# Optimization experiments

Measured on AMD Instinct MI355X. Metric: run time of the kernel, lower is better.

The kernel has to match this reference:

```python
"""Hybrid bidirectional encoder trunk with parallel head groups (Hymba-style), run for two request batches.

Each layer:
  h = RMSNorm(x)
  p = h @ W_in  (one combined projection whose columns are partitioned among three mixers)
    mixer A (short gated conv, D/4 channels):   gB * conv3_centred(gC * xA)
    mixer B (differential attention, D/2 width): (softmax(q1 k1^T) - lambda softmax(q2 k2^T)) v, sub-RMSNorm, *(1-lambda_init)
    mixer C (chunked spatial-gating MLP, D/4):   u * (W_s RMSNorm(v) + b) within 128-token chunks, per head group
  x = x + concat(A, B, C) @ W_out
  x = x + relu(RMSNorm(x) @ W_up)^2 @ W_down
Inputs:  x_prompt (BATCH, SEQ, D_MODEL), x_sample (DEC_BATCH, DEC_SEQ, D_MODEL), per-layer weights stacked on a leading DEPTH axis.
Outputs: (y_prompt (BATCH, SEQ, D_MODEL), y_sample (DEC_BATCH, DEC_SEQ, D_MODEL)).
"""
import math
import jax, jax.numpy as jnp
from jax import lax

D_MODEL = 2048
BATCH = 2
SEQ = 4096
DEPTH = 2
DEC_BATCH = 2
DEC_SEQ = 16384

CONV_CH = D_MODEL // 4
CONV_WIDTH = 3
ATT_HD = 64
ATT_VD = 2 * ATT_HD
ATT_WIDTH = D_MODEL // 2
ATT_HEADS = ATT_WIDTH // ATT_VD
ATT_QK = ATT_HEADS * 2 * ATT_HD
ROT_DIM = ATT_HD // 4
ROPE_THETA = 500000.0
Q_BLOCK = 128
MLP_WIDTH = D_MODEL // 4
CHUNK = 128
MLP_HD = 128
MLP_HEADS = MLP_WIDTH // MLP_HD
D_FF = 4 * D_MODEL
EPS = 1e-6
SPLIT_SIZES = (CONV_CH, CONV_CH, CONV_CH, ATT_QK, ATT_QK, ATT_WIDTH, MLP_WIDTH, MLP_WIDTH)
IN_WIDTH = 3 * CONV_CH + 2 * ATT_QK + ATT_WIDTH + 2 * MLP_WIDTH
MIX_WIDTH = CONV_CH + ATT_WIDTH + MLP_WIDTH


def rms_norm(x, g):
    xf = x.astype(jnp.float32)
    y = xf * lax.rsqrt(jnp.mean(xf * xf, axis=-1, keepdims=True) + EPS)
    return (y * g.astype(jnp.float32)).astype(x.dtype)


def rope_tables(s):
    inv = ROPE_THETA ** (-jnp.arange(0, ROT_DIM, 2, dtype=jnp.float32) / ROT_DIM)
    ang = jnp.arange(s, dtype=jnp.float32)[:, None] * inv[None, :]
    return jnp.cos(ang), jnp.sin(ang)


def apply_partial_rope(x, cos, sin):
    half = ROT_DIM // 2
    xf = x.astype(jnp.float32)
    x1 = xf[..., :half]
    x2 = xf[..., half:ROT_DIM]
    c = cos[None, :, None, None, :]
    s = sin[None, :, None, None, :]
    out = jnp.concatenate([x1 * c - x2 * s, x2 * c + x1 * s, xf[..., ROT_DIM:]], axis=-1)
    return out.astype(x.dtype)


def short_conv_mixer(xa, gb, gc, w_conv):
    z = gc * xa
    zp = jnp.pad(z, ((0, 0), (1, 1), (0, 0)))
    conv = w_conv[0] * zp[:, :-2] + w_conv[1] * zp[:, 1:-1] + w_conv[2] * zp[:, 2:]
    return gb * conv


def diff_attention(q, k, v, lam, g_subln, lambda_init):
    b, s = q.shape[0], q.shape[1]
    nb = s // Q_BLOCK
    qb = q.reshape(b, nb, Q_BLOCK, ATT_HEADS, 2, ATT_HD).swapaxes(0, 1)
    scale = ATT_HD ** -0.5

    def block(qblk):
        sc = jnp.einsum('bqhcd,bkhcd->bhcqk', qblk, k).astype(jnp.float32) * scale
        p = jax.nn.softmax(sc, axis=-1)
        a = p[:, :, 0] - lam * p[:, :, 1]
        return jnp.einsum('bhqk,bkhe->bqhe', a.astype(v.dtype), v)

    o = lax.map(block, qb)
    o = o.swapaxes(0, 1).reshape(b, s, ATT_HEADS, ATT_VD)
    o = rms_norm(o, g_subln) * (1.0 - lambda_init)
    return o.reshape(b, s, ATT_WIDTH)


def chunk_spatial_gating(u, v, w_s, b_s, g_v):
    b, s, _ = u.shape
    n = s // CHUNK
    vn = rms_norm(v.reshape(b, n, CHUNK, MLP_HEADS, MLP_HD), g_v)
    mixed = jnp.einsum('hqp,bnphd->bnqhd', w_s, vn) + b_s.T[None, None, :, :, None]
    return u * mixed.reshape(b, s, MLP_WIDTH)


def encoder_layer(x, l, cos, sin, norm1_g, w_in, conv_w, q_norm_g, k_norm_g,
                  lam_q1, lam_k1, lam_q2, lam_k2, subln_g, sgu_norm_g, sgu_w, sgu_b,
                  w_out, norm2_g, w_up, w_down):
    b, s, _ = x.shape
    h = rms_norm(x, norm1_g[l])
    proj = h @ w_in[l]
    points = []
    acc = 0
    for sz in SPLIT_SIZES[:-1]:
        acc += sz
        points.append(acc)
    a_x, a_b, a_c, q, k, v, c_u, c_v = jnp.split(proj, points, axis=-1)

    out_a = short_conv_mixer(a_x, a_b, a_c, conv_w[l])

    q = q.reshape(b, s, ATT_HEADS, 2, ATT_HD)
    k = k.reshape(b, s, ATT_HEADS, 2, ATT_HD)
    v = v.reshape(b, s, ATT_HEADS, ATT_VD)
    q = apply_partial_rope(rms_norm(q, q_norm_g[l]), cos, sin)
    k = apply_partial_rope(rms_norm(k, k_norm_g[l]), cos, sin)
    lambda_init = 0.8 - 0.6 * math.exp(-0.3 * l)
    lam = (jnp.exp(jnp.sum(lam_q1[l].astype(jnp.float32) * lam_k1[l].astype(jnp.float32)))
           - jnp.exp(jnp.sum(lam_q2[l].astype(jnp.float32) * lam_k2[l].astype(jnp.float32)))
           + lambda_init)
    out_b = diff_attention(q, k, v, lam, subln_g[l], lambda_init)

    out_c = chunk_spatial_gating(jax.nn.gelu(c_u), jax.nn.gelu(c_v), sgu_w[l], sgu_b[l], sgu_norm_g[l])

    mixed = jnp.concatenate([out_a, out_b, out_c], axis=-1)
    x = x + mixed @ w_out[l]

    h2 = rms_norm(x, norm2_g[l])
    x = x + jnp.square(jax.nn.relu(h2 @ w_up[l])) @ w_down[l]
    return x


def run_trunk(x, norm1_g, w_in, conv_w, q_norm_g, k_norm_g, lam_q1, lam_k1, lam_q2, lam_k2,
              subln_g, sgu_norm_g, sgu_w, sgu_b, w_out, norm2_g, w_up, w_down):
    cos, sin = rope_tables(x.shape[1])
    for l in range(DEPTH):
        x = encoder_layer(x, l, cos, sin, norm1_g, w_in, conv_w, q_norm_g, k_norm_g,
                          lam_q1, lam_k1, lam_q2, lam_k2, subln_g, sgu_norm_g, sgu_w, sgu_b,
                          w_out, norm2_g, w_up, w_down)
    return x


def setup_inputs(seed: int = 0) -> dict:
    key = jax.random.key(seed)
    ks = jax.random.split(key, 20)
    f32 = jnp.float32

    def nrm(k, shape, scale):
        return jax.random.normal(k, shape, f32) * scale

    def gain(k, shape):
        return 1.0 + 0.02 * jax.random.normal(k, shape, f32)

    return {
        "x_prompt": nrm(ks[0], (BATCH, SEQ, D_MODEL), 1.0),
        "x_sample": nrm(ks[1], (DEC_BATCH, DEC_SEQ, D_MODEL), 1.0),
        "norm1_g": gain(ks[2], (DEPTH, D_MODEL)),
        "w_in": nrm(ks[3], (DEPTH, D_MODEL, IN_WIDTH), D_MODEL ** -0.5),
        "conv_w": nrm(ks[4], (DEPTH, CONV_WIDTH, CONV_CH), CONV_WIDTH ** -0.5),
        "q_norm_g": gain(ks[5], (DEPTH, ATT_HD)),
        "k_norm_g": gain(ks[6], (DEPTH, ATT_HD)),
        "lam_q1": nrm(ks[7], (DEPTH, ATT_HD), 0.1),
        "lam_k1": nrm(ks[8], (DEPTH, ATT_HD), 0.1),
        "lam_q2": nrm(ks[9], (DEPTH, ATT_HD), 0.1),
        "lam_k2": nrm(ks[10], (DEPTH, ATT_HD), 0.1),
        "subln_g": gain(ks[11], (DEPTH, ATT_VD)),
        "sgu_norm_g": gain(ks[12], (DEPTH, MLP_HD)),
        "sgu_w": nrm(ks[13], (DEPTH, MLP_HEADS, CHUNK, CHUNK), CHUNK ** -0.5),
        "sgu_b": 1.0 + nrm(ks[14], (DEPTH, MLP_HEADS, CHUNK), 0.01),
        "w_out": nrm(ks[15], (DEPTH, MIX_WIDTH, D_MODEL), MIX_WIDTH ** -0.5),
        "norm2_g": gain(ks[16], (DEPTH, D_MODEL)),
        "w_up": nrm(ks[17], (DEPTH, D_MODEL, D_FF), D_MODEL ** -0.5),
        "w_down": nrm(ks[18], (DEPTH, D_FF, D_MODEL), D_FF ** -0.5),
    }


def reference(x_prompt, x_sample, norm1_g, w_in, conv_w, q_norm_g, k_norm_g, lam_q1, lam_k1,
              lam_q2, lam_k2, subln_g, sgu_norm_g, sgu_w, sgu_b, w_out, norm2_g, w_up, w_down):
    y_prompt = run_trunk(x_prompt, norm1_g, w_in, conv_w, q_norm_g, k_norm_g, lam_q1, lam_k1,
                         lam_q2, lam_k2, subln_g, sgu_norm_g, sgu_w, sgu_b, w_out, norm2_g,
                         w_up, w_down)
    y_sample = run_trunk(x_sample, norm1_g, w_in, conv_w, q_norm_g, k_norm_g, lam_q1, lam_k1,
                         lam_q2, lam_k2, subln_g, sgu_norm_g, sgu_w, sgu_b, w_out, norm2_g,
                         w_up, w_down)
    return (y_prompt, y_sample)
```

## Files before the change

### kernel.hip

```cpp
#include <hip/hip_runtime.h>
#include <hip/hip_cooperative_groups.h>
#include <hip/hip_bf16.h>
#include <cstdio>
#include <cstdint>
namespace cg = cooperative_groups;
namespace pg8 {
#define PG8_LAS __attribute__((address_space(3)))
typedef unsigned short bf16_t;
typedef short bf16x8 __attribute__((ext_vector_type(8)));
typedef float f32x4 __attribute__((ext_vector_type(4)));
typedef unsigned u32x4 __attribute__((ext_vector_type(4)));
constexpr int BM = 256, BK = 64, HALF = 128, HTB = HALF * BK * 2  , STAGE_BYTES = 8 * HTB, NXCD = 8, WGM = 8;

__host__ __device__ __forceinline__ int lds_byte(int r, int c) { const int st = (r >> 4) * 2 + (c >> 5), rr = r & 15, cc = c & 31, ob = rr * 64 + cc * 2; return st * 1024 + (ob ^ (((ob >> 9) & 1) << 5)); }
__host__ __device__ __forceinline__ void stage_rc(int b, int& R, int& C) { const int st = b / 1024, sb = b % 1024, swz = sb ^ (((sb >> 9) & 1) << 5); R = (st >> 1) * 16 + swz / 64; C = (st & 1) * 32 + (swz % 64) / 2; }
__host__ __device__ __forceinline__ int perm32(int rho) { const int n = rho >> 4, i = rho & 15; return 8 * (i >> 2) + 4 * n + (i & 3); }

struct Unit { int pm, pn; };
struct Gemm { const bf16_t* A; const bf16_t* Bt; int M, N, K, lda, ldb; };

struct StaticOrder {
    int nM, nN, nwg, G, c;
    __host__ __device__ void init(int M, int N, int G_, int c_) { nM = M / BM; nN = N / BM; nwg = nM * nN; G = G_; c = c_; }
    __host__ __device__ bool next(int i, Unit& u) const {
// ... 184 lines not shown
#ifndef PROBE_REP_ATT
#define PROBE_REP_ATT 1
#endif
#ifndef PROBE_REP_UP
#define PROBE_REP_UP 1
#endif
#ifndef PROBE_XSYNC
#define PROBE_XSYNC 0
#endif
#ifndef PROBE_REP_MISC
#define PROBE_REP_MISC 1
#endif
#ifndef PROBE_REP_WIN
#define PROBE_REP_WIN 1
#endif
#ifndef PHM
#define PHM 127
#endif
#ifndef MK_SINGLE
#define MK_SINGLE 1
#endif
constexpr int DM = 2048, MP = 8192, M_ALL = 40960, SEQ_P = 4096, SEQ_S = 16384, INW = 5632, DFF = 8192, NLAYER = 2;
constexpr int OFF_AX = 0, OFF_AB = 512, OFF_AC = 1024, OFF_Q = 1536, OFF_K = 2560, OFF_V = 3584, OFF_CU = 4608, OFF_CV = 5120;
constexpr int MIX_A = 0, MIX_B = 512, MIX_C = 1536;
constexpr float EPS = 1e-6f;
constexpr float C2 = 0.18033688011112042f;
constexpr size_t MiB = 1u << 20;
constexpr int LDH = DFF + 128;
constexpr size_t WS_WT = 1 * MiB, WT_LAYER = 96 * MiB, WT_IN = 0, WT_OUT = 22 * MiB, WT_UP = 30 * MiB, WT_DN = 62 * MiB;
constexpr size_t WS_XN = 194 * MiB, WS_H = 356 * MiB, WS_PROJ = 356 * MiB, WS_MIX = 796 * MiB, WS_END = 1008 * MiB;
static_assert(WT_DN + (size_t)DM * LDH * 2 <= WT_LAYER && WS_WT + 2 * WT_LAYER <= WS_XN && WS_XN + (size_t)M_ALL * DM * 2 <= WS_H && WS_PROJ + (size_t)M_ALL * INW * 2 <= WS_MIX && WS_MIX + (size_t)M_ALL * DM * 2 <= WS_END && WS_H + (size_t)M_ALL * LDH * 2 <= WS_END, "ws map");
constexpr int NWAVES = 8, LDS_BYTES = 147456;

typedef unsigned short bf16;
typedef unsigned v4u __attribute__((ext_vector_type(4)));
typedef unsigned v2u __attribute__((ext_vector_type(2)));
typedef float f32x4 __attribute__((ext_vector_type(4)));
#define DI __device__ __forceinline__

DI unsigned pk2(float lo, float hi) { return pg8::cvt_pk_bf16(lo, hi); }
DI float bflo(unsigned u) { return __uint_as_float(u << 16); }
DI float bfhi(unsigned u) { return __uint_as_float(u & 0xffff0000u); }
DI float wave_sum(float v) {
#pragma unroll
    for (int o = 1; o < 64; o <<= 1) v += __shfl_xor(v, o);
    return v;
}
DI float wave_max(float v) {
#pragma unroll
    for (int o = 1; o < 64; o <<= 1) v = fmaxf(v, __shfl_xor(v, o));
    return v;
}
DI float gelu_tanh(float x) {
    const float z = x * (0.7978845608028654f + 0.035677408136300125f * x * x);
    const float e = __builtin_amdgcn_exp2f(-2.8853900817779268f * z);
    return x * __builtin_amdgcn_rcpf(1.0f + e);
}

DI void transpose_item(const float* W, int K, int N, bf16* WT, int ldt, const float* gain, float* scr, int item, int lane) {
    const int nblk = N / 32, kb = item / nblk, nb = item % nblk, k0 = 64 * kb, n0 = 32 * nb;
#pragma unroll 32
    for (int i = 0; i < 32; ++i) { const int kk = 2 * i + (lane >> 5); scr[kk * 33 + (lane & 31)] = W[(size_t)(k0 + kk) * N + n0 + (lane & 31)] * (gain ? gain[k0 + kk] : 1.0f); }
    asm volatile("s_waitcnt lgkmcnt(0)" ::: "memory");
    const int c = lane & 7;
#pragma unroll
    for (int j = 0; j < 4; ++j) { const int n = (lane >> 3) + 8 * j; const float* s = scr + (8 * c) * 33 + n;
        v4u o; o.x = pk2(s[0 * 33], s[1 * 33]); o.y = pk2(s[2 * 33], s[3 * 33]); o.z = pk2(s[4 * 33], s[5 * 33]); o.w = pk2(s[6 * 33], s[7 * 33]);
        *(v4u*)(WT + (size_t)(n0 + n) * ldt + k0 + 8 * c) = o; }
    asm volatile("s_waitcnt lgkmcnt(0)" ::: "memory");
}
DI void xb_row(const float* xrow, bf16* orow, float* ssp, int lane) {
    const f32x4* xr = (const f32x4*)xrow + lane;
    f32x4 v[8]; float s = 0.f;
#pragma unroll
    for (int j = 0; j < 8; ++j) { v[j] = xr[64 * j]; s += (v[j].x * v[j].x + v[j].y * v[j].y) + (v[j].z * v[j].z + v[j].w * v[j].w); }
    s = wave_sum(s);
    if (lane == 0) *ssp = s;
    v2u* o8 = (v2u*)orow + lane;
#pragma unroll
    for (int j = 0; j < 8; ++j) { v2u w; w.x = pk2(v[j].x, v[j].y); w.y = pk2(v[j].z, v[j].w); o8[64 * j] = w; }
}

__constant__ double ROPE_INV[8] = {1.0, 0.19392274474868576, 0.03760603093086393, 0.007292664737217109, 0.001414213562373095, 0.0002742481756762073, 5.318295896944988e-05, 1.031338537721246e-05};
DI void qk_row(bf16* P, int row, int pos, const float* qg, const float* kg, int lane) {
    bf16* p = P + (size_t)row * INW + OFF_Q + lane * 32;
    v4u raw[4];
#pragma unroll
    for (int i = 0; i < 4; ++i) raw[i] = *(const v4u*)(p + 8 * i);
    float x[32];
#pragma unroll
    for (int i = 0; i < 4; ++i) { x[8 * i + 0] = bflo(raw[i].x); x[8 * i + 1] = bfhi(raw[i].x); x[8 * i + 2] = bflo(raw[i].y); x[8 * i + 3] = bfhi(raw[i].y);
        x[8 * i + 4] = bflo(raw[i].z); x[8 * i + 5] = bfhi(raw[i].z); x[8 * i + 6] = bflo(raw[i].w); x[8 * i + 7] = bfhi(raw[i].w); }
    float ss = 0.f;
#pragma unroll
    for (int i = 0; i < 32; ++i) ss += x[i] * x[i];
    ss += __shfl_xor(ss, 1);
    const float rstd = 1.0f / sqrtf(ss * (1.f / 64.f) + EPS);
    const bool isq = lane < 32; const int half = lane & 1;
    const float* g = (isq ? qg : kg) + half * 32;
#pragma unroll
    for (int i = 0; i < 8; ++i) { const f32x4 gg = *(const f32x4*)(g + 4 * i); x[4 * i] *= rstd * gg.x; x[4 * i + 1] *= rstd * gg.y; x[4 * i + 2] *= rstd * gg.z; x[4 * i + 3] *= rstd * gg.w; }
    const double t = (double)pos * ROPE_INV[lane & 7] * 0.15915494309189535;
    const float fr = (float)(t - rint(t));
    const float cs = __builtin_amdgcn_cosf(fr), sn = __builtin_amdgcn_sinf(fr);
#pragma unroll
    for (int i = 0; i < 8; ++i) { const float c = __shfl(cs, i), s = __shfl(sn, i);
        if (half == 0) { const float a = x[i], b = x[i + 8]; x[i] = a * c - b * s; x[i + 8] = b * c + a * s; } }
    const float sc = isq ? C2 : 1.0f;
#pragma unroll
    for (int i = 0; i < 4; ++i) { v4u w; w.x = pk2(x[8 * i] * sc, x[8 * i + 1] * sc); w.y = pk2(x[8 * i + 2] * sc, x[8 * i + 3] * sc); w.z = pk2(x[8 * i + 4] * sc, x[8 * i + 5] * sc); w.w = pk2(x[8 * i + 6] * sc, x[8 * i + 7] * sc);
        *(v4u*)(p + 8 * i) = w; }
}
DI void unpack8(const v4u r, float* x) { x[0] = bflo(r.x); x[1] = bfhi(r.x); x[2] = bflo(r.y); x[3] = bfhi(r.y); x[4] = bflo(r.z); x[5] = bfhi(r.z); x[6] = bflo(r.w); x[7] = bfhi(r.w); }
DI void conv_row(const bf16* P, bf16* MIX, int row, int pos, int S, const float* cw, int lane) {
    const bf16* p = P + (size_t)row * INW + lane * 8;
    const v4u z4 = {0u, 0u, 0u, 0u};
    const v4u xa0 = *(const v4u*)(p + OFF_AX), gc0 = *(const v4u*)(p + OFF_AC), gb0 = *(const v4u*)(p + OFF_AB);
    const v4u xam = pos > 0 ? *(const v4u*)(p - INW + OFF_AX) : z4, gcm = pos > 0 ? *(const v4u*)(p - INW + OFF_AC) : z4;
    const v4u xap = pos < S - 1 ? *(const v4u*)(p + INW + OFF_AX) : z4, gcp = pos < S - 1 ? *(const v4u*)(p + INW + OFF_AC) : z4;
    float a0[8], c0[8], b0[8], am[8], cm[8], ap[8], cp[8];
    unpack8(xa0, a0); unpack8(gc0, c0); unpack8(gb0, b0); unpack8(xam, am); unpack8(gcm, cm); unpack8(xap, ap); unpack8(gcp, cp);
    float w0[8], w1[8], w2[8];
#pragma unroll
    for (int i = 0; i < 2; ++i) { const f32x4 a = *(const f32x4*)(cw + lane * 8 + 4 * i), b = *(const f32x4*)(cw + 512 + lane * 8 + 4 * i), c = *(const f32x4*)(cw + 1024 + lane * 8 + 4 * i);
        w0[4 * i] = a.x; w0[4 * i + 1] = a.y; w0[4 * i + 2] = a.z; w0[4 * i + 3] = a.w; w1[4 * i] = b.x; w1[4 * i + 1] = b.y; w1[4 * i + 2] = b.z; w1[4 * i + 3] = b.w;
        w2[4 * i] = c.x; w2[4 * i + 1] = c.y; w2[4 * i + 2] = c.z; w2[4 * i + 3] = c.w; }
    float o[8];
#pragma unroll
    for (int j = 0; j < 8; ++j) o[j] = b0[j] * (w0[j] * (cm[j] * am[j]) + w1[j] * (c0[j] * a0[j]) + w2[j] * (cp[j] * ap[j]));
    v4u w; w.x = pk2(o[0], o[1]); w.y = pk2(o[2], o[3]); w.z = pk2(o[4], o[5]); w.w = pk2(o[6], o[7]);
    *(v4u*)(MIX + (size_t)row * DM + MIX_A + lane * 8) = w;
}

namespace att {
using bf16x8 = __attribute__((ext_vector_type(8))) short;
using s16x4  = __attribute__((ext_vector_type(4))) short;
using f32x16 = __attribute__((ext_vector_type(16))) float;
using u32x4  = __attribute__((ext_vector_type(4))) unsigned;
constexpr int KVBLK = 64;
constexpr int SHM_V = 16384, SHM_K = 16384, SCR_OFF = 133120;
#define KSWZ(row, colB) ((row) * 256 + ((colB) ^ (((row) & 15) << 4)))
#define SBAR() __builtin_amdgcn_sched_barrier(0)
DI int crow(int r, int hi) { return (r & 3) + 8 * (r >> 2) + 4 * hi; }
DI unsigned cvtpk(float lo, float hi) { unsigned r; asm volatile("v_cvt_pk_bf16_f32 %0, %1, %2" : "=v"(r) : "v"(lo), "v"(hi)); return r; }
DI int v_st(int k, int c) { const int kk = (k & ~0xC) | ((k & 4) << 1) | ((k & 8) >> 1); return ((kk >> 3) * 4 + (c >> 5)) * 512 + ((kk & 7) * 32 + (c & 31)) * 2; }
DI int v_rd_base(int lane) { return ((lane & 3) << 3) | (((lane >> 2) & 3) << 6) | (((lane >> 4) & 1) << 5) | (((lane >> 5) & 1) << 8); }
constexpr int v_rd_off(int d0, int ks, int half) { return d0 * 512 + ks * 4096 + half * 2048; }
template <int OFF> DI s16x4 tr_read(int vb) { s16x4 r; asm volatile("ds_read_b64_tr_b16 %0, %1 offset:%2" : "=&v"(r) : "v"(vb), "i"(OFF) : "memory"); return r; }
template <int D0> DI void pv_one(f32x16& od, int vb, bf16x8 pa0, bf16x8 pa1, bf16x8 pa2, bf16x8 pa3) {
  const s16x4 l0 = tr_read<v_rd_off(D0, 0, 0)>(vb), h0 = tr_read<v_rd_off(D0, 0, 1)>(vb), l1 = tr_read<v_rd_off(D0, 1, 0)>(vb), h1 = tr_read<v_rd_off(D0, 1, 1)>(vb);
  const s16x4 l2 = tr_read<v_rd_off(D0, 2, 0)>(vb), h2 = tr_read<v_rd_off(D0, 2, 1)>(vb), l3 = tr_read<v_rd_off(D0, 3, 0)>(vb), h3 = tr_read<v_rd_off(D0, 3, 1)>(vb);
  asm volatile("s_waitcnt lgkmcnt(0)" ::: "memory"); SBAR();
#define PK(L, H) (bf16x8){L[0], L[1], L[2], L[3], H[0], H[1], H[2], H[3]}
  od = __builtin_amdgcn_mfma_f32_32x32x16_bf16(pa0, PK(l0, h0), od, 0, 0, 0);
  od = __builtin_amdgcn_mfma_f32_32x32x16_bf16(pa1, PK(l1, h1), od, 0, 0, 0);
  od = __builtin_amdgcn_mfma_f32_32x32x16_bf16(pa2, PK(l2, h2), od, 0, 0, 0);
  od = __builtin_amdgcn_mfma_f32_32x32x16_bf16(pa3, PK(l3, h3), od, 0, 0, 0);
#undef PK
}
DI void pv_d0(f32x16* o, int vb, bf16x8 pa0, bf16x8 pa1, bf16x8 pa2, bf16x8 pa3) {
  pv_one<0>(o[0], vb, pa0, pa1, pa2, pa3); pv_one<1>(o[1], vb, pa0, pa1, pa2, pa3); pv_one<2>(o[2], vb, pa0, pa1, pa2, pa3); pv_one<3>(o[3], vb, pa0, pa1, pa2, pa3);
}
template <bool SHIFT> DI void qkt(f32x16& p0, f32x16& p1, const char* Ks, const bf16x8* qr, int r32, int hi, int c, float negmb) {
  if constexpr (SHIFT) {
#pragma unroll
    for (int r = 0; r < 16; ++r) { p0[r] = negmb; p1[r] = negmb; }
  } else { p0 = f32x16{}; p1 = f32x16{}; }
#pragma unroll
  for (int d0 = 0; d0 < 4; ++d0) { const int cb = (c * 64 + d0 * 16 + hi * 8) * 2;
    const bf16x8 b0 = *reinterpret_cast<const bf16x8*>(Ks + KSWZ(r32, cb));
    const bf16x8 b1 = *reinterpret_cast<const bf16x8*>(Ks + KSWZ(32 + r32, cb));
    p0 = __builtin_amdgcn_mfma_f32_32x32x16_bf16(b0, qr[d0], p0, 0, 0, 0);
    p1 = __builtin_amdgcn_mfma_f32_32x32x16_bf16(b1, qr[d0], p1, 0, 0, 0); }
}
DI void expA(f32x16& p0) {
#pragma unroll
  for (int r = 0; r < 16; ++r) p0[r] = __builtin_amdgcn_exp2f(p0[r]);
}
DI void finishSM(f32x16& p0, f32x16& p1, float& l_reg, bf16x8& pa0, bf16x8& pa1, bf16x8& pa2, bf16x8& pa3) {
#pragma unroll
  for (int r = 0; r < 16; ++r) p1[r] = __builtin_amdgcn_exp2f(p1[r]);
  float ps = 0.f;
#pragma unroll
  for (int r = 0; r < 16; ++r) ps += p0[r];
#pragma unroll
  for (int r = 0; r < 16; ++r) ps += p1[r];
  l_reg += ps;
#define PK4(P, BASE, OUT) do { unsigned a0 = cvtpk(P[BASE + 0], P[BASE + 1]), a1 = cvtpk(P[BASE + 2], P[BASE + 3]);   \
    unsigned b0 = cvtpk(P[BASE + 4], P[BASE + 5]), b1 = cvtpk(P[BASE + 6], P[BASE + 7]);                              \
    auto r0 = __builtin_amdgcn_permlane32_swap(a0, b0, false, false); auto r1 = __builtin_amdgcn_permlane32_swap(a1, b1, false, false); \
    u32x4 w = {r0[0], r1[0], r0[1], r1[1]}; OUT = *reinterpret_cast<bf16x8*>(&w); } while (0)
  PK4(p0, 0, pa0); PK4(p0, 8, pa1); PK4(p1, 0, pa2); PK4(p1, 8, pa3);
#undef PK4
}
DI unsigned cvtpk2(float lo, float hi) { typedef float f2_t __attribute__((ext_vector_type(2))); typedef __bf16 b2_t __attribute__((ext_vector_type(2))); f2_t v = {lo, hi}; b2_t b = __builtin_convertvector(v, b2_t); return __builtin_bit_cast(unsigned, b); }
template <int I> DI void vrd(s16x4& l, s16x4& h, int vb) { constexpr int ks = I >> 2, d0 = I & 3; l = tr_read<v_rd_off(d0, ks, 0)>(vb); h = tr_read<v_rd_off(d0, ks, 1)>(vb); }
#define TIEWAIT(N, L, H) asm volatile("s_waitcnt lgkmcnt(" #N ")" : "+v"(L), "+v"(H))
#define PK4B(P, BASE, OUT) do { unsigned a0 = cvtpk2(P[BASE + 0], P[BASE + 1]), a1 = cvtpk2(P[BASE + 2], P[BASE + 3]);   \
    unsigned b0 = cvtpk2(P[BASE + 4], P[BASE + 5]), b1 = cvtpk2(P[BASE + 6], P[BASE + 7]);                              \
    auto r0 = __builtin_amdgcn_permlane32_swap(a0, b0, false, false); auto r1 = __builtin_amdgcn_permlane32_swap(a1, b1, false, false); \
    u32x4 w = {r0[0], r1[0], r0[1], r1[1]}; OUT = *reinterpret_cast<bf16x8*>(&w); } while (0)
#define PKV(L, H) (bf16x8){L[0], L[1], L[2], L[3], H[0], H[1], H[2], H[3]}
#define PVSTEP(i, N, PA, SL, SH, NL, NH) do { TIEWAIT(N, SL, SH); o[(i) & 3] = __builtin_amdgcn_mfma_f32_32x32x16_bf16(PA, PKV(SL, SH), o[(i) & 3], 0, 0, 0); \
    if constexpr ((i) + 3 < 16) vrd<((i) + 3 < 16 ? (i) + 3 : 15)>(NL, NH, vb); } while (0)
DI void finish_pv(f32x16& p0, f32x16& p1, float& l_reg, f32x16* o, int vb) {
  s16x4 l0, h0, l1, h1, l2, h2, l3, h3;
  vrd<0>(l0, h0, vb); vrd<1>(l1, h1, vb); vrd<2>(l2, h2, vb);
  bf16x8 pa0, pa1, pa2, pa3;
  PK4B(p0, 0, pa0); PK4B(p0, 8, pa1);
  PVSTEP(0, 4, pa0, l0, h0, l3, h3); PVSTEP(1, 4, pa0, l1, h1, l0, h0); PVSTEP(2, 4, pa0, l2, h2, l1, h1); PVSTEP(3, 4, pa0, l3, h3, l2, h2);
  PVSTEP(4, 4, pa1, l0, h0, l3, h3); PVSTEP(5, 4, pa1, l1, h1, l0, h0); PVSTEP(6, 4, pa1, l2, h2, l1, h1); PVSTEP(7, 4, pa1, l3, h3, l2, h2);
  PK4B(p1, 0, pa2); PK4B(p1, 8, pa3);
  PVSTEP(8, 4, pa2, l0, h0, l3, h3); PVSTEP(9, 4, pa2, l1, h1, l0, h0); PVSTEP(10, 4, pa2, l2, h2, l1, h1); PVSTEP(11, 4, pa2, l3, h3, l2, h2);
  PVSTEP(12, 4, pa3, l0, h0, l3, h3); PVSTEP(13, 4, pa3, l1, h1, l0, h0); PVSTEP(14, 2, pa3, l2, h2, l1, h1); PVSTEP(15, 0, pa3, l3, h3, l2, h2);
  float ps = 0.f;
#pragma unroll
  for (int r = 0; r < 16; ++r) ps += p0[r];
#pragma unroll
  for (int r = 0; r < 16; ++r) ps += p1[r];
  l_reg += ps;
}
DI void glds16(const void* gsrc, unsigned lds_dst) { unsigned keep;
  asm volatile("s_mov_b32 %0, m0\n\ts_mov_b32 m0, %2\n\ts_nop 0\n\tglobal_load_lds_dwordx4 %1, off\n\ts_mov_b32 m0, %0" : "=&s"(keep) : "v"(gsrc), "s"(lds_dst) : "memory"); }
#define WAIT_BAR(N) asm volatile("s_waitcnt vmcnt(" #N ") lgkmcnt(0)\n\ts_barrier" ::: "memory")
template <bool SHIFT> DI void attn_unit(const bf16* __restrict__ Qb, const bf16* __restrict__ Kh, const bf16* __restrict__ Vh, bf16* __restrict__ Ob, int seq, char* lds,
                  float negmb, float lam, const float* __restrict__ gsub, float post) {
  int tid = threadIdx.x; asm volatile("" : "+v"(tid));
  const int lane = tid & 63, r32 = lane & 31, hi = lane >> 5; const int wid = __builtin_amdgcn_readfirstlane(tid >> 6), c = wid >> 2, wq = wid & 3;
  char* K_ring = lds; char* V_ring = lds + 3 * SHM_K;
  float* wsf = (float*)(lds + SCR_OFF) + wid * 64;
  const unsigned lds0 = (unsigned)(uintptr_t)lds;
  float l_reg = 0.f; f32x16 o[4] = {}; bf16x8 qr[4];
  const bf16* Qw = Qb + (size_t)(wq * 32 + r32) * INW + c * 64 + hi * 8;
#pragma unroll
  for (int d0 = 0; d0 < 4; ++d0) qr[d0] = *reinterpret_cast<const bf16x8*>(Qw + d0 * 16);
  const bf16* ksrc0; const bf16* ksrc1; const bf16* vsrc0; const bf16* vsrc1;
  { const int row0 = 8 * wid + (lane >> 4), row1 = row0 + 4, cp = lane & 15;
    ksrc0 = Kh + (size_t)row0 * INW + ((cp ^ (row0 & 15)) << 3); ksrc1 = Kh + (size_t)row1 * INW + ((cp ^ (row1 & 15)) << 3);
    const int kk = 8 * wid + ((lane & 31) >> 2), kkey = (kk & ~0xC) | ((kk & 4) << 1) | ((kk & 8) >> 1), cc = (lane >> 5) * 32 + (lane & 3) * 8;
    vsrc0 = Vh + (size_t)kkey * INW + cc; vsrc1 = vsrc0 + 64; }
  const unsigned kdst = lds0 + (unsigned)wid * 2048u, vdst = lds0 + 3u * SHM_K + (unsigned)wid * 2048u;
#define DMA_K(t, slot) do { const size_t to_ = (size_t)(t) * (KVBLK * INW); const unsigned d_ = (unsigned)__builtin_amdgcn_readfirstlane(kdst + (unsigned)(slot)); glds16(ksrc0 + to_, d_); glds16(ksrc1 + to_, d_ + 1024u); } while (0)
#define DMA_V(t, slot) do { const size_t to_ = (size_t)(t) * (KVBLK * INW); const unsigned d_ = (unsigned)__builtin_amdgcn_readfirstlane(vdst + (unsigned)(slot)); glds16(vsrc0 + to_, d_); glds16(vsrc1 + to_, d_ + 1024u); } while (0)
  const int vb0 = (int)(lds0 + 3u * SHM_K) + v_rd_base(lane);
  f32x16 pA0, pA1, pB0, pB1; const int NT = seq / KVBLK;
  int s0 = 0, s1 = SHM_K, s2 = 2 * SHM_K;
#define ROT() do { const int t_ = s0; s0 = s1; s1 = s2; s2 = t_; } while (0)
  DMA_K(0, 0); DMA_K(1, SHM_K); DMA_V(0, 0);
  WAIT_BAR(4);
  DMA_K(2, 2 * SHM_K); DMA_V(1, SHM_K);
  qkt<SHIFT>(pA0, pA1, K_ring, qr, r32, hi, c, negmb); expA(pA0); expA(pA1);
#define ITER(CUR0, CUR1, PRV0, PRV1, j) do { \
    WAIT_BAR(4); \
    { const int tk_ = ((j) + 2 < NT) ? (j) + 2 : NT - 1, tv_ = ((j) + 1 < NT) ? (j) + 1 : NT - 1; DMA_K(tk_, s0); DMA_V(tv_, s2); } \
    SBAR(); qkt<SHIFT>(CUR0, CUR1, K_ring + s1, qr, r32, hi, c, negmb); \
    finish_pv(PRV0, PRV1, l_reg, o, vb0 + s0); expA(CUR0); expA(CUR1); \
    ROT(); } while (0)
  for (int j = 1; j + 1 < NT; j += 2) {
    ITER(pB0, pB1, pA0, pA1, j);
    ITER(pA0, pA1, pB0, pB1, j + 1);
  }
  ITER(pB0, pB1, pA0, pA1, NT - 1);
  WAIT_BAR(0);
  finish_pv(pB0, pB1, l_reg, o, vb0 + s0);
#undef ITER
#undef ROT
#undef DMA_K
#undef DMA_V
  int lane_e = lane; asm volatile("" : "+v"(lane_e));
  {
  const int lane = lane_e, r32 = lane & 31, hi = lane >> 5;
  { auto rr = __builtin_amdgcn_permlane32_swap(__float_as_uint(l_reg), __float_as_uint(l_reg), false, false); l_reg = __uint_as_float(rr[0]) + __uint_as_float(rr[1]); }
  if (hi == 0) wsf[r32] = l_reg;
  asm volatile("s_waitcnt lgkmcnt(0)" ::: "memory");
  __syncthreads();
  float* XY = (float*)lds + (c == 0 ? 16384 : 0) + wq * 4096;
#pragma unroll
  for (int r = 0; r < 16; ++r) { const float rl = __builtin_amdgcn_rcpf(wsf[crow(r, hi)]);
#pragma unroll
    for (int d0 = 0; d0 < 4; ++d0) XY[(d0 * 16 + r) * 64 + lane] = o[d0][r] * rl; }
  }
  __syncthreads();
  { int tid2 = threadIdx.x; asm volatile("" : "+v"(tid2));
    const int ch = tid2 & 15; const f32x4 g0 = *(const f32x4*)(gsub + ch * 8), g1 = *(const f32x4*)(gsub + ch * 8 + 4);
#pragma unroll
    for (int j = 0; j < 4; ++j) {
      const int row = (tid2 >> 4) + 32 * j, rr = row & 31;
      const int fi = (row >> 5) * 4096 + ((ch >> 2) * 16 + (rr & 3) + 4 * (rr >> 3)) * 64 + ((rr >> 2) & 1) * 32 + (ch & 3) * 8;
      const float* xp_ = (const float*)lds + fi;
      const f32x4 x0 = *(const f32x4*)(xp_), x1 = *(const f32x4*)(xp_ + 4), y0 = *(const f32x4*)(xp_ + 16384), y1 = *(const f32x4*)(xp_ + 16384 + 4);
      const f32x4 d0v = y0 - x0 * lam, d1v = y1 - x1 * lam;
      float ss = (d0v[0] * d0v[0] + d0v[1] * d0v[1]) + (d0v[2] * d0v[2] + d0v[3] * d0v[3]) + (d1v[0] * d1v[0] + d1v[1] * d1v[1]) + (d1v[2] * d1v[2] + d1v[3] * d1v[3]);
      ss += __shfl_xor(ss, 1); ss += __shfl_xor(ss, 2); ss += __shfl_xor(ss, 4); ss += __shfl_xor(ss, 8);
      const float rs = post / sqrtf(ss * (1.f / 128.f) + EPS);
      const f32x4 e0 = d0v * g0 * rs, e1 = d1v * g1 * rs;
      v4u w; w.x = pk2(e0[0], e0[1]); w.y = pk2(e0[2], e0[3]); w.z = pk2(e1[0], e1[1]); w.w = pk2(e1[2], e1[3]);
      *(v4u*)(Ob + (size_t)row * DM + ch * 8) = w; }
  }
  __syncthreads();
}
#undef SBAR
}

DI void sgu_unit(const bf16* P, bf16* MIX, int chunk, int hd, const float* Ws, const float* bs, const float* gv, char* lds) {
    using att::bf16x8; using att::f32x16;
    int tid = threadIdx.x; asm volatile("" : "+v"(tid));
    const int wid = tid >> 6, lane = tid & 63, r32 = lane & 31, hi = lane >> 5;
    bf16* vnT = (bf16*)lds;
    { const int p = tid >> 2, qtr = tid & 3; const bf16* src = P + (size_t)(chunk * 128 + p) * INW + OFF_CV + hd * 128 + qtr * 32;
      v4u raw[4];
#pragma unroll
      for (int i = 0; i < 4; ++i) raw[i] = *(const v4u*)(src + 8 * i);
      float x[32];
#pragma unroll
      for (int i = 0; i < 4; ++i) unpack8(raw[i], x + 8 * i);
      float ss = 0.f;
#pragma unroll
      for (int i = 0; i < 32; ++i) { x[i] = gelu_tanh(x[i]); ss += x[i] * x[i]; }
      ss += __shfl_xor(ss, 1); ss += __shfl_xor(ss, 2);
      const float rstd = 1.0f / sqrtf(ss * (1.f / 128.f) + EPS);
#pragma unroll
      for (int i = 0; i < 32; ++i) { const float v = x[i] * rstd * gv[qtr * 32 + i]; vnT[(qtr * 32 + i) * 136 + p] = (bf16)(pk2(v, 0.f) & 0xffffu); }
    }
    __syncthreads();
    const int qb = wid >> 1;
    bf16x8 a[8];
#pragma unroll
    for (int ks = 0; ks < 8; ++ks) { const float* w = Ws + (size_t)(32 * qb + r32) * 128 + 16 * ks + 8 * hi; const f32x4 w0 = *(const f32x4*)w, w1 = *(const f32x4*)(w + 4);
        att::u32x4 u = {pk2(w0.x, w0.y), pk2(w0.z, w0.w), pk2(w1.x, w1.y), pk2(w1.z, w1.w)}; a[ks] = *reinterpret_cast<bf16x8*>(&u); }
#pragma unroll
    for (int dd = 0; dd < 2; ++dd) { const int db = 2 * (wid & 1) + dd;
// ... 47 lines not shown
        __builtin_amdgcn_s_sleep(1);
        if ((++sp & 255u) == 0u) { if (xb_ld(&bar[XB_TMO])) break; if (sp > XB_SPIN_CAP) { atomicAdd(&bar[XB_TMO], 1u); break; } }
    }
    nloc = mine > 0u ? mine : 1u; nx = cnt > 0u ? cnt : 1u;
}

__device__ __forceinline__ void xcd_barrier(const XcdBarrier& b) {
    asm volatile("s_waitcnt vmcnt(0)" ::: "memory");
    __syncthreads();
    if (threadIdx.x == 0) {
        unsigned* bar = b.bar;
        __builtin_amdgcn_s_waitcnt(0);
        unsigned nloc = b.st[0], nx = b.st[1];
        if (nloc == 0u) { xcd_barrier_complete(bar, b.x, nloc, nx); b.st[0] = nloc; b.st[1] = nx; }
        const unsigned old = xb_add(&bar[XB_XSUB(b.x)], 1u);
        const unsigned gen = old / nloc;
        if (old + 1u == (gen + 1u) * nloc) {
            __builtin_amdgcn_fence(__ATOMIC_RELEASE, "agent");
            asm volatile("s_waitcnt vmcnt(0)" ::: "memory");
            const unsigned og = xb_add(&bar[XB_TOP], 1u);
            const unsigned tg = og / nx;
            if (og + 1u == (tg + 1u) * nx) xb_add(&bar[XB_TOPGEN], 1u);
            else XB_SPIN(xb_ld(&bar[XB_TOPGEN]) == tg, bar);
            __builtin_amdgcn_fence(__ATOMIC_ACQUIRE, "agent");
            xb_add(&bar[XB_XGEN(b.x)], 1u);
            asm volatile("s_waitcnt vmcnt(0)" ::: "memory");
        } else {
            XB_SPIN(xb_ld(&bar[XB_XGEN(b.x)]) == gen, bar);
            __builtin_amdgcn_fence(__ATOMIC_ACQUIRE, "agent");
            asm volatile("s_waitcnt vmcnt(0)" ::: "memory");
        }
    }
    __syncthreads();
}

struct Args { const float* in[19]; float* out; unsigned char* ws; int ph_lo, ph_hi; };
constexpr int N_PHASES = 1 + 6 * NLAYER;

__global__ void __launch_bounds__(NWAVES * 64, 2) mk_fwd(Args args) {
    extern __shared__ __attribute__((aligned(16))) unsigned char lds[];
    cg::grid_group grid = cg::this_grid();
    const int G = gridDim.x; const int bx = blockIdx.x; const int vcu = (G % 8 == 0) ? (bx % 8) * (G / 8) + bx / 8 : bx;
    const int NGW = G * NWAVES;
    unsigned char* ws = args.ws;
    const float* xp = args.in[0]; const float* xs = args.in[1];
    float* out = args.out;
    bf16* XN = (bf16*)(ws + WS_XN); bf16* PROJ = (bf16*)(ws + WS_PROJ); bf16* MIX = (bf16*)(ws + WS_MIX); bf16* HB = (bf16*)(ws + WS_H);

    volatile LAS unsigned* MISC = (volatile LAS unsigned*)((LAS unsigned char*)lds + 131072 + 320);
    if (threadIdx.x < 32) MISC[threadIdx.x] = 0u;
    __syncthreads();
    const XcdBarrier bar = xcd_barrier_post((unsigned*)ws, MISC + 8);
    for (int ph = args.ph_lo; ph < args.ph_hi; ++ph) {
        int tid = threadIdx.x; asm volatile("" : "+v"(tid));
        const int lane = tid & 63, wave = __builtin_amdgcn_readfirstlane(tid >> 6), gw = vcu * NWAVES + wave;
        const int l = (ph - 1) / 6, k = (ph == 0) ? -1 : ((ph - 1) % 6);
        float* const RS = (float*)(ws + 65536);
        const unsigned char* wl = ws + WS_WT + (size_t)(l < 0 ? 0 : l) * WT_LAYER;
        if (ph == 0) {
#if PHM & 1
            for (int rep = 0; rep < PROBE_REP_MISC; ++rep) {
            float* scr = (float*)(lds + wave * 16384);
            constexpr int I_IN = 32 * 176, I_OUT = 32 * 64, I_UP = 32 * 256, I_DN = 128 * 64, I_L = I_IN + I_OUT + I_UP + I_DN;
            for (int it = gw; it < NLAYER * I_L; it += NGW) {
                const int ll = it / I_L; int r = it % I_L; unsigned char* wb = ws + WS_WT + (size_t)ll * WT_LAYER;
                if (r < I_IN) { transpose_item(args.in[3] + (size_t)ll * DM * INW, DM, INW, (bf16*)(wb + WT_IN), DM, args.in[2] + ll * DM, scr, r, lane); continue; } r -= I_IN;
                if (r < I_OUT) { transpose_item(args.in[15] + (size_t)ll * DM * DM, DM, DM, (bf16*)(wb + WT_OUT), DM, nullptr, scr, r, lane); continue; } r -= I_OUT;
                if (r < I_UP) { transpose_item(args.in[17] + (size_t)ll * DM * DFF, DM, DFF, (bf16*)(wb + WT_UP), DM, args.in[16] + ll * DM, scr, r, lane); continue; } r -= I_UP;
                transpose_item(args.in[18] + (size_t)ll * DFF * DM, DFF, DM, (bf16*)(wb + WT_DN), LDH, nullptr, scr, r, lane);
            }
            for (int m = gw; m < M_ALL; m += NGW) xb_row(m < MP ? xp + (size_t)m * DM : xs + (size_t)(m - MP) * DM, XN + (size_t)m * DM, RS + m, lane);
            for (int i = gw * 64 + lane; i < 3 * M_ALL; i += NGW * 64) RS[M_ALL + i] = 0.f;
            }
#endif
        } else if (k == 0) {
#if PHM & 2
            pg8::Gemm g{XN, (const bf16*)(wl + WT_IN), M_ALL, INW, DM, DM, DM}; pg8::StaticOrder S; S.init(M_ALL, INW, G, bx);
            pg8::EpiBf16<0> E{PROJ, INW, RS + (size_t)(2 * l) * M_ALL};
            for (int rep = 0; rep < PROBE_REP_WIN; ++rep)
            pg8::gemm_phase<pg8::EpiBf16<0>, pg8::StaticOrder, true, true>((PG8_LAS unsigned char*)lds, g, S, E);
#endif
        } else if (k == 1) {
#if PHM & 4
            const float* qg = args.in[5] + l * 64; const float* kg = args.in[6] + l * 64; const float* cw = args.in[4] + l * 1536;
            for (int m = gw; m < M_ALL; m += NGW) {
                const int pos = m < MP ? (m & (SEQ_P - 1)) : ((m - MP) & (SEQ_S - 1)); const int S = m < MP ? SEQ_P : SEQ_S;
                qk_row(PROJ, m, pos, qg, kg, lane);
                conv_row(PROJ, MIX, m, pos, S, cw, lane);
            }
            for (int u = vcu; u < (M_ALL / 128) * 4; u += G) { const int chunk = u >> 2, hd = u & 3;
                sgu_unit(PROJ, MIX, chunk, hd, args.in[13] + ((size_t)l * 4 + hd) * 128 * 128, args.in[14] + (l * 4 + hd) * 128, args.in[12] + l * 128, (char*)lds); }
#endif
        } else if (k == 2) {
#if PHM & 8
            const float linit = (l == 0) ? 0.2f : 0.35550906759096934f;
            const float s1 = wave_sum(args.in[7][l * 64 + lane] * args.in[8][l * 64 + lane]), s2 = wave_sum(args.in[9][l * 64 + lane] * args.in[10][l * 64 + lane]);
            const float lam = __uint_as_float(__builtin_amdgcn_readfirstlane(__float_as_uint(expf(s1) - expf(s2) + linit)));
            const float gq = wave_max(fabsf(args.in[5][l * 64 + lane])), gk = wave_max(fabsf(args.in[6][l * 64 + lane]));
            const float negmb = __uint_as_float(__builtin_amdgcn_readfirstlane(__float_as_uint(-(C2 * 64.0f * gq * gk))));
            for (int rep = 0; rep < PROBE_REP_ATT; ++rep)
            for (int t = vcu; t < 2560; t += G) {
                int pair, qb, seq, seqrow0;
                if (t < 2048) { const int i = t >> 8, v = t & 255; const int idx = (v >> 5) * 256 + i * 32 + (v & 31); pair = idx >> 7; qb = idx & 127; seq = SEQ_S; seqrow0 = MP + (pair >> 3) * SEQ_S; }
                else { const int t2 = t - 2048, i = t2 >> 8, v = t2 & 255; pair = 2 * (v >> 5) + i; qb = v & 31; seq = SEQ_P; seqrow0 = (pair >> 3) * SEQ_P; }
                const int h = pair & 7; const size_t row0 = (size_t)seqrow0 + (size_t)qb * 128;
                if (negmb >= -64.0f)
                att::attn_unit<false>(PROJ + row0 * INW + OFF_Q + h * 128, PROJ + (size_t)seqrow0 * INW + OFF_K + h * 128, PROJ + (size_t)seqrow0 * INW + OFF_V + h * 128,
                               MIX + row0 * DM + MIX_B + h * 128, seq, (char*)lds, 0.f, lam, args.in[11] + l * 128, 1.0f - linit);
                else
                att::attn_unit<true>(PROJ + row0 * INW + OFF_Q + h * 128, PROJ + (size_t)seqrow0 * INW + OFF_K + h * 128, PROJ + (size_t)seqrow0 * INW + OFF_V + h * 128,
                               MIX + row0 * DM + MIX_B + h * 128, seq, (char*)lds, negmb, lam, args.in[11] + l * 128, 1.0f - linit);
            }
#endif
        } else if (k == 3 || k == 5) {
#if PHM & 16
            pg8::Gemm g; if (k == 3) g = pg8::Gemm{MIX, (const bf16*)(wl + WT_OUT), M_ALL, DM, DM, DM, DM}; else g = pg8::Gemm{HB, (const bf16*)(wl + WT_DN), M_ALL, DM, DFF, LDH, LDH};
            pg8::StaticOrder S; S.init(M_ALL, DM, G, bx);
            pg8::EpiResF32 E;
            if (k == 3 && l == 0) E = pg8::EpiResF32{xp, xs, MP / 256, nullptr, nullptr, DM, XN, DM, RS + (size_t)1 * M_ALL};
            else if (k == 3) E = pg8::EpiResF32{nullptr, nullptr, 0, XN, nullptr, DM, XN, DM, RS + (size_t)3 * M_ALL};
            else if (l == 0) E = pg8::EpiResF32{nullptr, nullptr, 0, XN, nullptr, DM, XN, DM, RS + (size_t)2 * M_ALL};
            else E = pg8::EpiResF32{nullptr, nullptr, 0, XN, out, DM, nullptr, DM, nullptr};
            pg8::gemm_phase<pg8::EpiResF32, pg8::StaticOrder, true, true>((PG8_LAS unsigned char*)lds, g, S, E);
#endif
        } else {
#if PHM & 64
            pg8::Gemm g{XN, (const bf16*)(wl + WT_UP), M_ALL, DFF, DM, DM, DM}; pg8::StaticOrder S; S.init(M_ALL, DFF, G, bx);
            pg8::EpiBf16<2> E{HB, LDH, RS + (size_t)(2 * l + 1) * M_ALL};
            for (int rep = 0; rep < PROBE_REP_UP; ++rep)
            pg8::gemm_phase<pg8::EpiBf16<2>, pg8::StaticOrder, true, true>((PG8_LAS unsigned char*)lds, g, S, E);
#endif
        }
        if (ph + 1 < args.ph_hi) { if (ph == args.ph_lo) grid.sync(); else xcd_barrier(bar); }
    }
}

extern "C" void kernel_launch(void* const* d_in, const int* in_sizes, int n_in, void* d_out, int out_size, void* d_ws, size_t ws_size, hipStream_t stream) {
    static int grid = 0;
    if (grid == 0) {
        if (n_in != 19 || out_size != M_ALL * DM || ws_size < WS_END) { fprintf(stderr, "kernel_launch: unexpected shapes: n_in %d out %d ws %zu (need %zu)\n", n_in, out_size, ws_size, (size_t)WS_END); grid = -1; return; }
        int dev = 0, cus = 0, per_cu = 0;
        if (hipGetDevice(&dev) != hipSuccess || hipDeviceGetAttribute(&cus, hipDeviceAttributeMultiprocessorCount, dev) != hipSuccess) { fprintf(stderr, "kernel_launch: device query failed\n"); grid = -1; return; }
        if (hipFuncSetAttribute((const void*)mk_fwd, hipFuncAttributeMaxDynamicSharedMemorySize, LDS_BYTES) != hipSuccess) { fprintf(stderr, "kernel_launch: hipFuncSetAttribute failed\n"); grid = -1; return; }
        if (hipOccupancyMaxActiveBlocksPerMultiprocessor(&per_cu, (const void*)mk_fwd, NWAVES * 64, LDS_BYTES) != hipSuccess || per_cu < 1) { fprintf(stderr, "kernel_launch: occupancy query gave %d\n", per_cu); per_cu = 1; }
        (void)hipGetLastError();
        grid = cus * 1;
        fprintf(stderr, "kernel_launch: grid %d (cus %d, per_cu %d)\n", grid, cus, per_cu);
    }
    if (grid < 0) return;
    if (hipMemsetAsync(d_ws, 0, 65536, stream) != hipSuccess) { fprintf(stderr, "kernel_launch: memset failed\n"); return; }
    Args a{};
    for (int i = 0; i < 19; ++i) a.in[i] = (const float*)d_in[i];
    a.out = (float*)d_out; a.ws = (unsigned char*)d_ws;
#if MK_SINGLE
    a.ph_lo = 0; a.ph_hi = N_PHASES;
    { void* kargs[] = {&a}; hipError_t e = hipLaunchCooperativeKernel((const void*)mk_fwd, dim3(grid), dim3(NWAVES * 64), kargs, LDS_BYTES, stream);
      if (e != hipSuccess) fprintf(stderr, "kernel_launch: cooperative launch failed: %s\n", hipGetErrorString(e)); }
#else
    for (int ph = 0; ph < N_PHASES; ++ph) { a.ph_lo = ph; a.ph_hi = ph + 1; void* kargs[] = {&a};
        hipError_t e = hipLaunchCooperativeKernel((const void*)mk_fwd, dim3(grid), dim3(NWAVES * 64), kargs, LDS_BYTES, stream);
        if (e != hipSuccess) { fprintf(stderr, "kernel_launch: cooperative launch %d failed: %s\n", ph, hipGetErrorString(e)); break; } }
#endif
}
```

Before: 13.84 ms.

## Fuse query RMSNorm and RoPE into attention unit register loads

Query normalization, partial rotary embedding and scaling move out of the per-row elementwise phase and into the attention kernel, applied to Q registers right after they are loaded. The elementwise phase now only processes K rows, two rows per wave, which roughly halves its read/write traffic on the projection buffer. The cost is redundant trig and norm work inside each attention unit, overlapped with the initial K/V DMA, plus a different register layout for the rotation that must match the original semantics.

```diff
diff --git a/kernel.hip b/kernel.hip
--- a/kernel.hip
+++ b/kernel.hip
@@ -290,8 +290,10 @@
 }
 
 __constant__ double ROPE_INV[8] = {1.0, 0.19392274474868576, 0.03760603093086393, 0.007292664737217109, 0.001414213562373095, 0.0002742481756762073, 5.318295896944988e-05, 1.031338537721246e-05};
-DI void qk_row(bf16* P, int row, int pos, const float* qg, const float* kg, int lane) {
-    bf16* p = P + (size_t)row * INW + OFF_Q + lane * 32;
+DI void k_rows(bf16* P, int row2, const float* kg, int lane) {
+    const int row = row2 + (lane >> 5), l5 = lane & 31;
+    const int pos = row < MP ? (row & (SEQ_P - 1)) : ((row - MP) & (SEQ_S - 1));
+    bf16* p = P + (size_t)row * INW + OFF_K + l5 * 32;
     v4u raw[4];
 #pragma unroll
     for (int i = 0; i < 4; ++i) raw[i] = *(const v4u*)(p + 8 * i);
@@ -304,19 +306,18 @@
     for (int i = 0; i < 32; ++i) ss += x[i] * x[i];
     ss += __shfl_xor(ss, 1);
     const float rstd = 1.0f / sqrtf(ss * (1.f / 64.f) + EPS);
-    const bool isq = lane < 32; const int half = lane & 1;
-    const float* g = (isq ? qg : kg) + half * 32;
+    const int half = l5 & 1;
+    const float* g = kg + half * 32;
 #pragma unroll
     for (int i = 0; i < 8; ++i) { const f32x4 gg = *(const f32x4*)(g + 4 * i); x[4 * i] *= rstd * gg.x; x[4 * i + 1] *= rstd * gg.y; x[4 * i + 2] *= rstd * gg.z; x[4 * i + 3] *= rstd * gg.w; }
     const double t = (double)pos * ROPE_INV[lane & 7] * 0.15915494309189535;
     const float fr = (float)(t - rint(t));
     const float cs = __builtin_amdgcn_cosf(fr), sn = __builtin_amdgcn_sinf(fr);
 #pragma unroll
-    for (int i = 0; i < 8; ++i) { const float c = __shfl(cs, i), s = __shfl(sn, i);
-        if (half == 0) { const float a = x[i], b = x[i + 8]; x[i] = a * c - b * s; x[i + 8] = b * c + a * s; } }
-    const float sc = isq ? C2 : 1.0f;
-#pragma unroll
-    for (int i = 0; i < 4; ++i) { v4u w; w.x = pk2(x[8 * i] * sc, x[8 * i + 1] * sc); w.y = pk2(x[8 * i + 2] * sc, x[8 * i + 3] * sc); w.z = pk2(x[8 * i + 4] * sc, x[8 * i + 5] * sc); w.w = pk2(x[8 * i + 6] * sc, x[8 * i + 7] * sc);
+    for (int i = 0; i < 8; ++i) { const float c = __shfl(cs, (lane & 32) + i), s_ = __shfl(sn, (lane & 32) + i);
+        if (half == 0) { const float a = x[i], b = x[i + 8]; x[i] = a * c - b * s_; x[i + 8] = b * c + a * s_; } }
+#pragma unroll
+    for (int i = 0; i < 4; ++i) { v4u w; w.x = pk2(x[8 * i], x[8 * i + 1]); w.y = pk2(x[8 * i + 2], x[8 * i + 3]); w.z = pk2(x[8 * i + 4], x[8 * i + 5]); w.w = pk2(x[8 * i + 6], x[8 * i + 7]);
         *(v4u*)(p + 8 * i) = w; }
 }
 DI void unpack8(const v4u r, float* x) { x[0] = bflo(r.x); x[1] = bfhi(r.x); x[2] = bflo(r.y); x[3] = bfhi(r.y); x[4] = bflo(r.z); x[5] = bfhi(r.z); x[6] = bflo(r.w); x[7] = bfhi(r.w); }
@@ -432,7 +433,7 @@
   asm volatile("s_mov_b32 %0, m0\n\ts_mov_b32 m0, %2\n\ts_nop 0\n\tglobal_load_lds_dwordx4 %1, off\n\ts_mov_b32 m0, %0" : "=&s"(keep) : "v"(gsrc), "s"(lds_dst) : "memory"); }
 #define WAIT_BAR(N) asm volatile("s_waitcnt vmcnt(" #N ") lgkmcnt(0)\n\ts_barrier" ::: "memory")
 template <bool SHIFT> DI void attn_unit(const bf16* __restrict__ Qb, const bf16* __restrict__ Kh, const bf16* __restrict__ Vh, bf16* __restrict__ Ob, int seq, char* lds,
-                  float negmb, float lam, const float* __restrict__ gsub, float post) {
+                  float negmb, float lam, const float* __restrict__ gsub, float post, const float* __restrict__ qg, int qpos0) {
   int tid = threadIdx.x; asm volatile("" : "+v"(tid));
   const int lane = tid & 63, r32 = lane & 31, hi = lane >> 5; const int wid = __builtin_amdgcn_readfirstlane(tid >> 6), c = wid >> 2, wq = wid & 3;
   char* K_ring = lds; char* V_ring = lds + 3 * SHM_K;
@@ -455,6 +456,28 @@
   int s0 = 0, s1 = SHM_K, s2 = 2 * SHM_K;
 #define ROT() do { const int t_ = s0; s0 = s1; s1 = s2; s2 = t_; } while (0)
   DMA_K(0, 0); DMA_K(1, SHM_K); DMA_V(0, 0);
+  { float x[4][8]; float ss = 0.f;
+#pragma unroll
+    for (int d0 = 0; d0 < 4; ++d0) { const u32x4 u = __builtin_bit_cast(u32x4, qr[d0]);
+      x[d0][0] = __uint_as_float(u.x << 16); x[d0][1] = __uint_as_float(u.x & 0xffff0000u); x[d0][2] = __uint_as_float(u.y << 16); x[d0][3] = __uint_as_float(u.y & 0xffff0000u);
+      x[d0][4] = __uint_as_float(u.z << 16); x[d0][5] = __uint_as_float(u.z & 0xffff0000u); x[d0][6] = __uint_as_float(u.w << 16); x[d0][7] = __uint_as_float(u.w & 0xffff0000u);
+#pragma unroll
+      for (int e = 0; e < 8; ++e) ss += x[d0][e] * x[d0][e]; }
+    ss += __shfl_xor(ss, 32);
+    const float rstd = 1.0f / sqrtf(ss * (1.f / 64.f) + EPS);
+#pragma unroll
+    for (int d0 = 0; d0 < 4; ++d0) { const f32x4 g0 = *(const f32x4*)(qg + 16 * d0 + 8 * hi), g1 = *(const f32x4*)(qg + 16 * d0 + 8 * hi + 4);
+#pragma unroll
+      for (int e = 0; e < 4; ++e) { x[d0][e] *= rstd * g0[e]; x[d0][4 + e] *= rstd * g1[e]; } }
+    const double pos_d = (double)(qpos0 + wq * 32 + r32);
+#pragma unroll
+    for (int i = 0; i < 8; ++i) { const double t = pos_d * ROPE_INV[i] * 0.15915494309189535; const float fr = (float)(t - rint(t));
+      const float cs = __builtin_amdgcn_cosf(fr), sn = __builtin_amdgcn_sinf(fr);
+      const float y = __shfl_xor(x[0][i], 32);
+      x[0][i] = x[0][i] * cs + (hi ? y : -y) * sn; }
+#pragma unroll
+    for (int d0 = 0; d0 < 4; ++d0) { u32x4 w = {pk2(x[d0][0] * C2, x[d0][1] * C2), pk2(x[d0][2] * C2, x[d0][3] * C2), pk2(x[d0][4] * C2, x[d0][5] * C2), pk2(x[d0][6] * C2, x[d0][7] * C2)};
+      qr[d0] = __builtin_bit_cast(bf16x8, w); } }
   WAIT_BAR(4);
   DMA_K(2, 2 * SHM_K); DMA_V(1, SHM_K);
   qkt<SHIFT>(pA0, pA1, K_ring, qr, r32, hi, c, negmb); expA(pA0); expA(pA1);
@@ -668,10 +691,10 @@
 #endif
         } else if (k == 1) {
 #if PHM & 4
-            const float* qg = args.in[5] + l * 64; const float* kg = args.in[6] + l * 64; const float* cw = args.in[4] + l * 1536;
+            const float* kg = args.in[6] + l * 64; const float* cw = args.in[4] + l * 1536;
+            for (int m = 2 * gw; m < M_ALL; m += 2 * NGW) k_rows(PROJ, m, kg, lane);
             for (int m = gw; m < M_ALL; m += NGW) {
                 const int pos = m < MP ? (m & (SEQ_P - 1)) : ((m - MP) & (SEQ_S - 1)); const int S = m < MP ? SEQ_P : SEQ_S;
-                qk_row(PROJ, m, pos, qg, kg, lane);
                 conv_row(PROJ, MIX, m, pos, S, cw, lane);
             }
             for (int u = vcu; u < (M_ALL / 128) * 4; u += G) { const int chunk = u >> 2, hd = u & 3;
@@ -692,10 +715,10 @@
                 const int h = pair & 7; const size_t row0 = (size_t)seqrow0 + (size_t)qb * 128;
                 if (negmb >= -64.0f)
                 att::attn_unit<false>(PROJ + row0 * INW + OFF_Q + h * 128, PROJ + (size_t)seqrow0 * INW + OFF_K + h * 128, PROJ + (size_t)seqrow0 * INW + OFF_V + h * 128,
-                               MIX + row0 * DM + MIX_B + h * 128, seq, (char*)lds, 0.f, lam, args.in[11] + l * 128, 1.0f - linit);
+                               MIX + row0 * DM + MIX_B + h * 128, seq, (char*)lds, 0.f, lam, args.in[11] + l * 128, 1.0f - linit, args.in[5] + l * 64, qb * 128);
                 else
                 att::attn_unit<true>(PROJ + row0 * INW + OFF_Q + h * 128, PROJ + (size_t)seqrow0 * INW + OFF_K + h * 128, PROJ + (size_t)seqrow0 * INW + OFF_V + h * 128,
-                               MIX + row0 * DM + MIX_B + h * 128, seq, (char*)lds, negmb, lam, args.in[11] + l * 128, 1.0f - linit);
+                               MIX + row0 * DM + MIX_B + h * 128, seq, (char*)lds, negmb, lam, args.in[11] + l * 128, 1.0f - linit, args.in[5] + l * 64, qb * 128);
             }
 #endif
         } else if (k == 3 || k == 5) {
```

Measured after the change: 13.78 ms. No clear change (-0.5%).
